# Performance work log

Measured on AMD Instinct MI355X. Metric: run time of the kernel, lower is better.

The kernel has to match this reference:

```python
import math
import jax, jax.numpy as jnp
from jax import lax
import numpy as np

D_MODEL = 1024
BATCH = 1
SEQ = 16384
DEPTH = 1

EPS = 1e-6
SSM_WIDTH = 512
SSM_GROUP = 16
SSM_GROUPS = SSM_WIDTH // SSM_GROUP
SSM_STATE = 64
DT_MIN = 1e-3
DT_MAX = 1e-1
NSA_HEADS = 8
NSA_KV_HEADS = 2
GQA_RATIO = NSA_HEADS // NSA_KV_HEADS
HEAD_DIM = 64
NSA_WIDTH = NSA_HEADS * HEAD_DIM
KV_WIDTH = NSA_KV_HEADS * HEAD_DIM
CMP_LEN = 32
CMP_STRIDE = 16
CMP_HIDDEN = 256
SLC_LEN = 64
N_SEL = 16
N_LOCAL = 2
WINDOW = 512
Q_BLOCK = 128
BIG = 1e4
REL_BUCKETS = 32
REL_MAX_DIST = 128
D_FF = -(-8 * D_MODEL // (3 * 256)) * 256

IN_SIZES = [SSM_WIDTH, NSA_WIDTH] + [KV_WIDTH] * 6 + [3 * NSA_HEADS, 2 * D_MODEL]
IN_COLS = sum(IN_SIZES)
IN_SPLITS = [int(v) for v in np.cumsum(IN_SIZES)[:-1]]


def rmsnorm(x, g):
    x32 = x.astype(jnp.float32)
    y = x32 * lax.rsqrt(jnp.mean(x32 * x32, axis=-1, keepdims=True) + EPS)
    return (y * g.astype(jnp.float32)).astype(x.dtype)


def masked_softmax(logits, mask):
    l = jnp.where(mask, logits.astype(jnp.float32), -1e30)
    m = jnp.max(l, axis=-1, keepdims=True)
    p = jnp.exp(l - m) * mask
    return p / jnp.maximum(jnp.sum(p, axis=-1, keepdims=True), 1e-30)


def t5_bucket(dist):
    n = jnp.maximum(dist, 0)
    max_exact = REL_BUCKETS // 2
    nf = jnp.maximum(n, 1).astype(jnp.float32)
    large = max_exact + (jnp.log(nf / max_exact) / math.log(REL_MAX_DIST / max_exact)
                         * (REL_BUCKETS - max_exact)).astype(jnp.int32)
    large = jnp.minimum(large, REL_BUCKETS - 1)
    return jnp.where(n < max_exact, n, large)


def head_bias(rel_bias, dist):
    b = rel_bias.astype(jnp.float32)[t5_bucket(dist)]
    b = b.reshape(dist.shape + (NSA_KV_HEADS, GQA_RATIO))
    return jnp.transpose(b, (2, 3, 0, 1))


def s5_mixer(u, a_re, a_im, log_dt, b_re, b_im, c_re, c_im, d, w_glu):
    bsz, s, _ = u.shape
    f32 = jnp.float32
    lam = lax.complex(a_re.astype(f32), a_im.astype(f32))
    dt = jnp.exp(log_dt.astype(f32))[:, None]
    lam_bar = jnp.exp(lam * dt)
    b = lax.complex(b_re.astype(f32), b_im.astype(f32))
    b_bar = ((lam_bar - 1.0) / lam)[..., None] * b
    c = lax.complex(c_re.astype(f32), c_im.astype(f32))
    ug = u.astype(f32).reshape(bsz, s, SSM_GROUPS, SSM_GROUP)
    bu = jnp.einsum("bsgc,gpc->bsgp", ug.astype(jnp.complex64), b_bar)
    a = jnp.broadcast_to(lam_bar, bu.shape)

    def combine(e1, e2):
        a1, x1 = e1
        a2, x2 = e2
        return a1 * a2, a2 * x1 + x2

    _, states = lax.associative_scan(combine, (a, bu), axis=1)
    y = jnp.einsum("bsgp,gcp->bsgc", states, c).real \
        + d.astype(f32).reshape(SSM_GROUPS, SSM_GROUP) * ug
    y = y.reshape(bsz, s, SSM_WIDTH).astype(u.dtype)
    z = jax.nn.gelu(y)
    return z * jax.nn.sigmoid(z @ w_glu)


def compress(k, pos, w1, w2):
    bsz, s = k.shape[0], k.shape[1]
    n_cmp = (s - CMP_LEN) // CMP_STRIDE + 1
    idx = np.arange(n_cmp)[:, None] * CMP_STRIDE + np.arange(CMP_LEN)[None, :]
    blocks = k[:, idx] + pos[None, None, :, None, :]
    blocks = jnp.transpose(blocks, (0, 1, 3, 2, 4)).reshape(bsz, n_cmp, NSA_KV_HEADS, CMP_LEN * HEAD_DIM)
    return jax.nn.gelu(blocks @ w1) @ w2


def nsa_mixer(q, kc, vc, ks, vs, kw, vw, gates, rel_bias):
    bsz, s = q.shape[0], q.shape[1]
    n_cmp = kc.shape[1]
    n_slc = s // SLC_LEN
    n_sel = min(N_SEL, n_slc)
    n_qblk = s // Q_BLOCK
    cmp_end = jnp.asarray(np.arange(n_cmp) * CMP_STRIDE + CMP_LEN - 1, dtype=jnp.int32)
    ratio = SLC_LEN // CMP_STRIDE
    front = CMP_LEN // CMP_STRIDE - 1
    w_ov = [float(v) for v in np.convolve(np.ones(ratio), np.ones(CMP_LEN // CMP_STRIDE))]
    back = ratio * n_slc + len(w_ov) - 1 - front - n_cmp
    ks_t = jnp.transpose(ks.reshape(bsz, n_slc, SLC_LEN, NSA_KV_HEADS, HEAD_DIM), (0, 3, 1, 2, 4))
    vs_t = jnp.transpose(vs.reshape(bsz, n_slc, SLC_LEN, NSA_KV_HEADS, HEAD_DIM), (0, 3, 1, 2, 4))
    pad_w = ((0, 0), (WINDOW, 0), (0, 0), (0, 0))
    kw_pad = jnp.pad(kw, pad_w)
    vw_pad = jnp.pad(vw, pad_w)
    tab_t = rel_bias.astype(jnp.float32).T.reshape(NSA_KV_HEADS, GQA_RATIO, REL_BUCKETS)
    bi = jnp.arange(bsz).reshape(bsz, 1, 1, 1)
    gi = jnp.arange(NSA_KV_HEADS).reshape(1, NSA_KV_HEADS, 1, 1)
    gi6 = jnp.arange(NSA_KV_HEADS).reshape(1, NSA_KV_HEADS, 1, 1, 1, 1)
    ri6 = jnp.arange(GQA_RATIO).reshape(1, 1, GQA_RATIO, 1, 1, 1)
    blk = jnp.arange(n_slc)

    def block(i):
        s0 = i * Q_BLOCK
        t = s0 + jnp.arange(Q_BLOCK)
        qb = lax.dynamic_slice_in_dim(q, s0, Q_BLOCK, axis=1)
        gb = lax.dynamic_slice_in_dim(gates, s0, Q_BLOCK, axis=1)
        dist_c = t[:, None] - cmp_end[None, :]
        logit_c = jnp.einsum("bqgrd,bngd->bgrqn", qb, kc) + head_bias(rel_bias, dist_c)
        p_c = masked_softmax(logit_c, dist_c >= 0)
        o_c = jnp.einsum("bgrqn,bngd->bqgrd", p_c.astype(vc.dtype), vc)
        imp = jnp.pad(p_c.sum(axis=2), ((0, 0), (0, 0), (0, 0), (front, back)))
        p_slc = sum(w_ov[o] * imp[..., o:o + ratio * n_slc:ratio] for o in range(len(w_ov)))
        cur = t // SLC_LEN
        valid = blk[None, :] <= cur[:, None]
        forced = valid & ((blk[None, :] == 0) | (blk[None, :] >= cur[:, None] - (N_LOCAL - 1)))
        score = jnp.where(forced, BIG, jnp.where(valid, p_slc, -BIG))
        _, sel = lax.top_k(score, n_sel)
        ks_g = ks_t[bi, gi, sel]
        vs_g = vs_t[bi, gi, sel]
        pos_s = sel[..., None] * SLC_LEN + jnp.arange(SLC_LEN)
        dist_s = t[None, None, :, None, None] - pos_s
        bias_s = tab_t[gi6, ri6, t5_bucket(dist_s)[:, :, None]]
        logit_s = jnp.einsum("bqgrd,bgqksd->bgrqks", qb, ks_g) + bias_s
        kflat = n_sel * SLC_LEN
        p_s = masked_softmax(logit_s.reshape(bsz, NSA_KV_HEADS, GQA_RATIO, Q_BLOCK, kflat),
                             (dist_s >= 0).reshape(bsz, NSA_KV_HEADS, 1, Q_BLOCK, kflat))
        o_s = jnp.einsum("bgrqk,bgqkd->bqgrd", p_s.astype(vs.dtype),
                         vs_g.reshape(bsz, NSA_KV_HEADS, Q_BLOCK, kflat, HEAD_DIM))
        kwb = lax.dynamic_slice_in_dim(kw_pad, s0, WINDOW + Q_BLOCK, axis=1)
        vwb = lax.dynamic_slice_in_dim(vw_pad, s0, WINDOW + Q_BLOCK, axis=1)
        pos_w = s0 - WINDOW + jnp.arange(WINDOW + Q_BLOCK)
        dist_w = t[:, None] - pos_w[None, :]
        mask_w = (dist_w >= 0) & (dist_w < WINDOW) & (pos_w[None, :] >= 0)
        logit_w = jnp.einsum("bqgrd,bkgd->bgrqk", qb, kwb) + head_bias(rel_bias, dist_w)
        p_w = masked_softmax(logit_w, mask_w)
        o_w = jnp.einsum("bgrqk,bkgd->bqgrd", p_w.astype(vw.dtype), vwb)
        o = gb[..., 0:1] * o_c + gb[..., 1:2] * o_s + gb[..., 2:3] * o_w
        return o.reshape(bsz, Q_BLOCK, NSA_WIDTH)

    out = lax.map(block, jnp.arange(n_qblk))
    return jnp.transpose(out, (1, 0, 2, 3)).reshape(bsz, s, NSA_WIDTH)


def setup_inputs(seed: int = 0) -> dict:
    key = jax.random.key(seed)
    ks = jax.random.split(key, 32)
    nrm = lambda k, shape, scale: jax.random.normal(k, shape, jnp.float32) * scale
    L = DEPTH
    n_idx = jnp.arange(SSM_STATE, dtype=jnp.float32)
    return {
        "x": nrm(ks[0], (BATCH, SEQ, D_MODEL), 1.0),
        "norm_mix_g": 1.0 + nrm(ks[1], (L, D_MODEL), 0.01),
        "w_in": nrm(ks[2], (L, D_MODEL, IN_COLS), D_MODEL ** -0.5),
        "ssm_a_re": -0.5 + nrm(ks[3], (L, SSM_GROUPS, SSM_STATE), 0.01),
        "ssm_a_im": math.pi * n_idx + nrm(ks[4], (L, SSM_GROUPS, SSM_STATE), 0.01),
        "ssm_log_dt": jax.random.uniform(ks[5], (L, SSM_GROUPS), jnp.float32,
                                         math.log(DT_MIN), math.log(DT_MAX)),
        "ssm_b_re": nrm(ks[6], (L, SSM_GROUPS, SSM_STATE, SSM_GROUP), (2 * SSM_GROUP) ** -0.5),
        "ssm_b_im": nrm(ks[7], (L, SSM_GROUPS, SSM_STATE, SSM_GROUP), (2 * SSM_GROUP) ** -0.5),
        "ssm_c_re": nrm(ks[8], (L, SSM_GROUPS, SSM_GROUP, SSM_STATE), SSM_STATE ** -0.5),
        "ssm_c_im": nrm(ks[9], (L, SSM_GROUPS, SSM_GROUP, SSM_STATE), SSM_STATE ** -0.5),
        "ssm_d": nrm(ks[10], (L, SSM_WIDTH), 1.0),
        "ssm_w_glu": nrm(ks[11], (L, SSM_WIDTH, SSM_WIDTH), SSM_WIDTH ** -0.5),
        "w_up_ssm": nrm(ks[12], (L, SSM_WIDTH, D_MODEL), SSM_WIDTH ** -0.5),
        "cmp_pos_k": nrm(ks[13], (L, CMP_LEN, HEAD_DIM), 0.1),
        "cmp_pos_v": nrm(ks[14], (L, CMP_LEN, HEAD_DIM), 0.1),
        "cmp_w1_k": nrm(ks[15], (L, CMP_LEN * HEAD_DIM, CMP_HIDDEN), (CMP_LEN * HEAD_DIM) ** -0.5),
        "cmp_w2_k": nrm(ks[16], (L, CMP_HIDDEN, HEAD_DIM), CMP_HIDDEN ** -0.5),
        "cmp_w1_v": nrm(ks[17], (L, CMP_LEN * HEAD_DIM, CMP_HIDDEN), (CMP_LEN * HEAD_DIM) ** -0.5),
        "cmp_w2_v": nrm(ks[18], (L, CMP_HIDDEN, HEAD_DIM), CMP_HIDDEN ** -0.5),
        "rel_bias": nrm(ks[19], (REL_BUCKETS, NSA_HEADS), 0.5),
        "w_up_nsa": nrm(ks[20], (L, NSA_WIDTH, D_MODEL), NSA_WIDTH ** -0.5),
        "w_out": nrm(ks[21], (L, D_MODEL, D_MODEL), D_MODEL ** -0.5),
        "norm_ffn_g": 1.0 + nrm(ks[22], (L, D_MODEL), 0.01),
        "w_ffn_gate": nrm(ks[23], (L, D_MODEL, D_FF), D_MODEL ** -0.5),
        "w_ffn_up": nrm(ks[24], (L, D_MODEL, D_FF), D_MODEL ** -0.5),
        "w_ffn_down": nrm(ks[25], (L, D_FF, D_MODEL), D_FF ** -0.5),
        "norm_final_g": 1.0 + nrm(ks[26], (D_MODEL,), 0.01),
    }


def reference(x, norm_mix_g, w_in, ssm_a_re, ssm_a_im, ssm_log_dt, ssm_b_re, ssm_b_im,
              ssm_c_re, ssm_c_im, ssm_d, ssm_w_glu, w_up_ssm, cmp_pos_k, cmp_pos_v,
              cmp_w1_k, cmp_w2_k, cmp_w1_v, cmp_w2_v, rel_bias, w_up_nsa, w_out,
              norm_ffn_g, w_ffn_gate, w_ffn_up, w_ffn_down, norm_final_g):
    bsz, s, _ = x.shape
    kv_shape = (bsz, s, NSA_KV_HEADS, HEAD_DIM)
    for l in range(DEPTH):
        h = rmsnorm(x, norm_mix_g[l])
# ... rest of the reference not shown
```

## Files before the change

kernel.hip:

```cpp
#include <hip/hip_runtime.h>
#include <hip/hip_cooperative_groups.h>
#include <cstdio>
#include <cstdint>
namespace cg = cooperative_groups;

#ifndef MK_N_LAUNCHES
#define MK_N_LAUNCHES 1
#endif

namespace pg8 {
#define PG8_LAS __attribute__((address_space(3)))
typedef unsigned short bf16_t;
typedef short bf16x8 __attribute__((ext_vector_type(8)));
typedef float f32x4 __attribute__((ext_vector_type(4)));
typedef unsigned u32x4 __attribute__((ext_vector_type(4)));
constexpr int BM = 256, BK = 64, HALF = 128, HTB = HALF * BK * 2, STAGE_BYTES = 8 * HTB, NXCD = 8, WGM = 8;

__host__ __device__ __forceinline__ int lds_byte(int r, int c) { const int st = (r >> 4) * 2 + (c >> 5), rr = r & 15, cc = c & 31, ob = rr * 64 + cc * 2; return st * 1024 + (ob ^ (((ob >> 9) & 1) << 5)); }
__host__ __device__ __forceinline__ void stage_rc(int b, int& R, int& C) { const int st = b / 1024, sb = b % 1024, swz = sb ^ (((sb >> 9) & 1) << 5); R = (st >> 1) * 16 + swz / 64; C = (st & 1) * 32 + (swz % 64) / 2; }
__host__ __device__ __forceinline__ int perm32(int rho) { const int n = rho >> 4, i = rho & 15; return 8 * (i >> 2) + 4 * n + (i & 3); }

struct Unit { int pm, pn, ks, seg; };
struct Gemm { const bf16_t* A; const bf16_t* Bt; int M, N, K, ld; const bf16_t* A2; const bf16_t* Bt2; };

// ... 76 lines not shown
            const bool last = (t == nt - 2);
            const char* a1 = cA + (size_t)(t + 1) * kstep;
            const char* a2 = last ? nA : cA + (size_t)(t + 2) * kstep; const char* b2 = last ? nB : cB + (size_t)(t + 2) * kstep;
            const char* a3 = a2 + kstep; const char* b3 = b2 + kstep;
            PG8_LDB(B0, 0, 0); PG8_LDB(B1, 0, 1); PG8_SCHED; PG8_LDA(At, 0, 0); PG8_STAGE(PG8_SA(1, 1), a1 + hstep, voffA);
            PG8_WAIT_V(8); PG8_WAIT_L(0); PG8_BAR; PG8_MMA(0, 0, At, B0); PG8_MMA(0, 1, At, B1); PG8_BAR; PG8_SCHED;
            PG8_LDA(At, 0, 1); PG8_STAGE(PG8_SB(0, 0), b2, voffB); PG8_STAGE(PG8_SB(0, 1), b2 + hstep, voffB); PG8_STAGE(PG8_SA(0, 0), a2, voffA);
            PG8_WAIT_V(8); PG8_WAIT_L(0); PG8_BAR; PG8_MMA(1, 0, At, B0); PG8_MMA(1, 1, At, B1); PG8_BAR; PG8_SCHED;
            PG8_LDB(B0, 1, 0); PG8_LDB(B1, 1, 1); PG8_SCHED; PG8_LDA(At, 1, 0); PG8_STAGE(PG8_SA(0, 1), a2 + hstep, voffA);
            PG8_WAIT_V(8); PG8_WAIT_L(0); PG8_BAR; PG8_MMA(0, 0, At, B0); PG8_MMA(0, 1, At, B1); PG8_BAR; PG8_SCHED;
            PG8_LDA(At, 1, 1); PG8_STAGE(PG8_SB(1, 0), b3, voffB); PG8_STAGE(PG8_SB(1, 1), b3 + hstep, voffB); PG8_STAGE(PG8_SA(1, 0), a3, voffA);
            PG8_WAIT_V(8); PG8_WAIT_L(0); PG8_BAR; PG8_MMA(1, 0, At, B0); PG8_MMA(1, 1, At, B1); PG8_BAR; PG8_SCHED;
        }
        if (wr == 0) PG8_BAR;
        E(acc, cur, wr, wc, fr, fq);
        if (!has_next) break;
        if (!nxt.seg) {
#pragma unroll
        for (int a = 0; a < 2; ++a)
#pragma unroll
            for (int b = 0; b < 2; ++b)
#pragma unroll
                for (int m = 0; m < 4; ++m)
#pragma unroll
                    for (int n = 0; n < 2; ++n) acc[a][b][m][n] = (f32x4){0.f, 0.f, 0.f, 0.f}; }
        cur = nxt; cA = nA; cB = nB; ++ui;
        if (wr == 1) PG8_BAR;
    }
    PG8_WAIT_V(0);
    PG8_BAR;
#undef PG8_SA
#undef PG8_SB
#undef PG8_STAGE
#undef PG8_LDA
#undef PG8_LDB
#undef PG8_MMA
#undef PG8_WAIT_V
#undef PG8_WAIT_L
#undef PG8_BAR
#undef PG8_SCHED
}
}

constexpr int S = 16384, DM = 1024, INC = 3864, NPJ = 4096, SSW = 512, NSW = 512, HD = 64, DFF = 2816;
constexpr int NGRP = 32, NST = 64, NCMP = 1023;
constexpr int NWAVES = 8;
constexpr int NPH = 12;
constexpr int CMP_KS = 4;
constexpr float EPS = 1e-6f;

constexpr size_t MiB = 1u << 20;
constexpr size_t WS_CTL = 0;
constexpr size_t WS_TAB = 1 * MiB;
constexpr size_t TAB_BF = 0, TAB_CF = 128 * 1024, TAB_LAM = 256 * 1024, TAB_LAM256 = 272 * 1024, TAB_POSB = 288 * 1024;
constexpr size_t WS_SSP = 1 * MiB + 512 * 1024;
constexpr size_t WS_F = 2 * MiB;
constexpr size_t WS_KVC = 3 * MiB;
constexpr size_t WS_WIN = 4 * MiB, WS_WGU = 12 * MiB, WS_WD = 23 * MiB, WS_WOUT = 29 * MiB, WS_WA = 31 * MiB, WS_WB = 32 * MiB, WS_WGLU = 33 * MiB, WS_WC1 = 34 * MiB;
constexpr size_t WS_XN = 36 * MiB;
constexpr size_t WS_Z = WS_XN, WS_ZG = WS_XN + 16 * MiB;
constexpr size_t WS_U = 68 * MiB, WS_O = WS_U;
constexpr size_t WS_Q = 84 * MiB;
constexpr size_t WS_KVH = 100 * MiB;
constexpr size_t WS_G = 124 * MiB;
constexpr size_t WS_GN = 188 * MiB;
constexpr size_t WS_MIX = 84 * MiB;
constexpr size_t WS_H = 100 * MiB;
constexpr size_t WS_VTW = 189 * MiB;
constexpr size_t WS_VTS = 193 * MiB;
constexpr size_t WS_KCB = 197 * MiB;
constexpr size_t WS_VTC = 197 * MiB + 512 * 1024;
constexpr size_t WS_PSLAB = 198 * MiB;
constexpr size_t WS_END = 254 * MiB;

constexpr int LDS_BYTES = 163840;

#define GAS __attribute__((address_space(1)))
#define LAS __attribute__((address_space(3)))
typedef unsigned short bf16;
typedef unsigned v4u __attribute__((ext_vector_type(4)));
typedef float f32x4 __attribute__((ext_vector_type(4)));
typedef float f32x2 __attribute__((ext_vector_type(2)));
typedef float f32x16 __attribute__((ext_vector_type(16)));
typedef short bf16x8 __attribute__((ext_vector_type(8)));
#define LDS_WAIT() asm volatile("s_waitcnt lgkmcnt(0)" ::: "memory")
#define VM_WAIT() asm volatile("s_waitcnt vmcnt(0)" ::: "memory")
typedef float f32x2c_t __attribute__((ext_vector_type(2))); typedef __bf16 bf16x2c_t __attribute__((ext_vector_type(2)));
__device__ __forceinline__ unsigned pk2(float lo, float hi) { f32x2c_t v = {lo, hi}; bf16x2c_t b = __builtin_convertvector(v, bf16x2c_t); return __builtin_bit_cast(unsigned, b); }
__device__ __forceinline__ unsigned f2bf(float f) { return pk2(f, 0.f) & 0xffffu; }
__device__ __forceinline__ float bf2f(bf16 v) { return __uint_as_float((unsigned)v << 16); }
using pg8::bflo; using pg8::bfhi; using pg8::sigm; using pg8::cvt_pk_bf16;
__device__ __forceinline__ float gelu_tanh(float y) {
    const float a = 0.7978845608028654f * (y + 0.044715f * y * y * y);
    const float e = __expf(2.0f * a);
    const float th = 1.0f - 2.0f * __builtin_amdgcn_rcpf(e + 1.0f);
    return 0.5f * y * (1.0f + th);
}
__device__ __forceinline__ float wave_sum(float v) {
#pragma unroll
    for (int o = 1; o < 64; o <<= 1) v += __shfl_xor(v, o);
    return v;
}
__device__ __forceinline__ float wave_max(float v) {
#pragma unroll
    for (int o = 1; o < 64; o <<= 1) v = fmaxf(v, __shfl_xor(v, o));
    return v;
}
// ... 141 lines not shown
__device__ __forceinline__ void tr_load(const TrDesc& d, float (&v)[32], int lane) {
    const int k0 = 64 * d.kb, c = 32 * d.nb + (lane & 31); const bool ok = c < d.ncols; const float* p = d.src + (size_t)(k0 + (lane >> 5)) * d.ld + c;
#pragma unroll
    for (int i = 0; i < 32; ++i) v[i] = ok ? p[(size_t)(2 * i) * d.ld] : 0.f;
    if (d.gain) {
#pragma unroll
        for (int i = 0; i < 32; ++i) v[i] *= d.gain[k0 + 2 * i + (lane >> 5)]; }
}
__device__ __forceinline__ void tr_finish(const TrDesc& d, const float (&v)[32], LAS float* scr, int lane) {
#pragma unroll
    for (int i = 0; i < 32; ++i) scr[(2 * i + (lane >> 5)) * 33 + (lane & 31)] = v[i];
    LDS_WAIT();
    const int cc = lane & 7, k0 = 64 * d.kb;
#pragma unroll
    for (int j = 0; j < 4; ++j) { const int n = (lane >> 3) + 8 * j; const LAS float* s = scr + (8 * cc) * 33 + n;
        v4u o; o.x = pk2(s[0 * 33], s[1 * 33]); o.y = pk2(s[2 * 33], s[3 * 33]); o.z = pk2(s[4 * 33], s[5 * 33]); o.w = pk2(s[6 * 33], s[7 * 33]);
        *(v4u*)(d.dst + (size_t)(d.drow + n) * d.dld + k0 + 8 * cc) = o; }
    LDS_WAIT();
}
__device__ __forceinline__ void rms_row_to_bf16(const float* xrow, const float* gain, bf16* orow, int lane) {
    const f32x4* xr = (const f32x4*)xrow + lane; const f32x4* gr = (const f32x4*)gain + lane;
    f32x4 v[4]; float s = 0.f;
#pragma unroll
    for (int j = 0; j < 4; ++j) { v[j] = xr[64 * j]; s += (v[j].x * v[j].x + v[j].y * v[j].y) + (v[j].z * v[j].z + v[j].w * v[j].w); }
    const float rstd = 1.0f / sqrtf(wave_sum(s) * (1.f / DM) + EPS);
    unsigned long long* o8 = (unsigned long long*)orow + lane;
#pragma unroll
    for (int j = 0; j < 4; ++j) { const f32x4 gq = gr[64 * j];
        o8[64 * j] = (unsigned long long)pk2(v[j].x * rstd * gq.x, v[j].y * rstd * gq.y) | ((unsigned long long)pk2(v[j].z * rstd * gq.z, v[j].w * rstd * gq.w) << 32); }
}
__device__ __forceinline__ void rms_rows2_to_bf16(const float* x0, const float* x1, const float* gain, bf16* o0, bf16* o1, int lane) {
    const f32x4* xa = (const f32x4*)x0 + lane; const f32x4* xb = (const f32x4*)x1 + lane; const f32x4* gr = (const f32x4*)gain + lane;
    f32x4 va[4], vb[4]; float sa = 0.f, sb = 0.f;
#pragma unroll
    for (int j = 0; j < 4; ++j) { va[j] = xa[64 * j]; vb[j] = xb[64 * j]; }
#pragma unroll
    for (int j = 0; j < 4; ++j) { sa += (va[j].x * va[j].x + va[j].y * va[j].y) + (va[j].z * va[j].z + va[j].w * va[j].w); sb += (vb[j].x * vb[j].x + vb[j].y * vb[j].y) + (vb[j].z * vb[j].z + vb[j].w * vb[j].w); }
    const float ra = 1.0f / sqrtf(wave_sum(sa) * (1.f / DM) + EPS), rb = 1.0f / sqrtf(wave_sum(sb) * (1.f / DM) + EPS);
    unsigned long long* pa = (unsigned long long*)o0 + lane; unsigned long long* pb = (unsigned long long*)o1 + lane;
#pragma unroll
    for (int j = 0; j < 4; ++j) { const f32x4 gq = gr[64 * j];
        pa[64 * j] = (unsigned long long)pk2(va[j].x * ra * gq.x, va[j].y * ra * gq.y) | ((unsigned long long)pk2(va[j].z * ra * gq.z, va[j].w * ra * gq.w) << 32);
        pb[64 * j] = (unsigned long long)pk2(vb[j].x * rb * gq.x, vb[j].y * rb * gq.y) | ((unsigned long long)pk2(vb[j].z * rb * gq.z, vb[j].w * rb * gq.w) << 32); }
}
__device__ __forceinline__ void rms_row_f32(float* xrow, const float* gain, int lane) {
    f32x4* xr = (f32x4*)xrow + lane; const f32x4* gr = (const f32x4*)gain + lane;
    f32x4 v[4]; float s = 0.f;
#pragma unroll
    for (int j = 0; j < 4; ++j) { v[j] = xr[64 * j]; s += (v[j].x * v[j].x + v[j].y * v[j].y) + (v[j].z * v[j].z + v[j].w * v[j].w); }
    const float rstd = 1.0f / sqrtf(wave_sum(s) * (1.f / DM) + EPS);
#pragma unroll
    for (int j = 0; j < 4; ++j) { const f32x4 gq = gr[64 * j]; xr[64 * j] = v[j] * rstd * gq; }
}
__device__ __forceinline__ void s5_tables(const Frame& F, const Args& args, int g) {
    const int lane = F.lane;
    const float* are = args.in[3]; const float* aim = args.in[4]; const float* ldt = args.in[5]; const float* bre = args.in[6]; const float* bim = args.in[7]; const float* cre = args.in[8]; const float* cim = args.in[9];
    const double dt = exp((double)ldt[g]);
    {   const int p = lane; const double ar = are[g * 64 + p], ai = aim[g * 64 + p];
        const double er = exp(ar * dt), lr = er * cos(ai * dt), li = er * sin(ai * dt);
        ((f32x2*)(F.ws + WS_TAB + TAB_LAM))[g * 64 + p] = (f32x2){(float)lr, (float)li};
        const double e2 = exp(ar * dt * 256.0), l2r = e2 * cos(ai * dt * 256.0), l2i = e2 * sin(ai * dt * 256.0);
        ((f32x2*)(F.ws + WS_TAB + TAB_LAM256))[g * 64 + p] = (f32x2){(float)l2r, (float)l2i}; }
#pragma unroll
    for (int nt = 0; nt < 4; ++nt) { const int col = 32 * nt + (lane & 31), p = col >> 1, ri = col & 1;
        const double ar = are[g * 64 + p], ai = aim[g * 64 + p];
        const double er = exp(ar * dt), lr = er * cos(ai * dt) - 1.0, li = er * sin(ai * dt);
        const double den = ar * ar + ai * ai, kr = (lr * ar + li * ai) / den, ki = (li * ar - lr * ai) / den;
        float v[8];
#pragma unroll
        for (int j = 0; j < 8; ++j) { const int c = 8 * (lane >> 5) + j; const double br = bre[(g * 64 + p) * 16 + c], bi = bim[(g * 64 + p) * 16 + c];
            v[j] = (float)(ri ? (kr * bi + ki * br) : (kr * br - ki * bi)); }
        v4u o; o.x = pk2(v[0], v[1]); o.y = pk2(v[2], v[3]); o.z = pk2(v[4], v[5]); o.w = pk2(v[6], v[7]);
        ((v4u*)(F.ws + WS_TAB + TAB_BF))[(g * 4 + nt) * 64 + lane] = o; }
#pragma unroll
    for (int ks = 0; ks < 4; ++ks) { const int ch = lane & 15; float v[8];
#pragma unroll
        for (int j = 0; j < 8; ++j) { const int k = 32 * ks + 8 * (lane >> 4) + j, p = k >> 1, ri = k & 1; v[j] = ri ? -cim[(g * 16 + ch) * 64 + p] : cre[(g * 16 + ch) * 64 + p]; }
        v4u o; o.x = pk2(v[0], v[1]); o.y = pk2(v[2], v[3]); o.z = pk2(v[4], v[5]); o.w = pk2(v[6], v[7]);
        ((v4u*)(F.ws + WS_TAB + TAB_CF))[(g * 4 + ks) * 64 + lane] = o; }
}
__device__ __forceinline__ void p0_prologue(const Frame& F, const Args& args) {
    LAS float* scr = (LAS float*)(F.lds + F.wave * 16384);
    const int gw = F.gw, NGW = F.ngw, lane = F.lane;
    if (F.wave == 0 && blockIdx.x < 32) s5_tables(F, args, (int)blockIdx.x);
    else if (F.wave == 1 && blockIdx.x < 128) {
        const int it = (int)blockIdx.x, kv = it >> 6, part = (it >> 2) & 15, cgp = it & 3;
        const float* pos = kv ? args.in[14] : args.in[13]; const float* w1 = kv ? args.in[17] : args.in[15]; float a = 0.f;
#pragma unroll 1
        for (int r0 = 128 * part; r0 < 128 * part + 128; r0 += 32) { float wv[32];
#pragma unroll
            for (int i = 0; i < 32; ++i) wv[i] = w1[(size_t)(r0 + i) * 256 + cgp * 64 + lane];
#pragma unroll
            for (int i = 0; i < 32; ++i) a += pos[r0 + i] * wv[i]; }
        ((float*)(F.ws + WS_TAB + TAB_POSB))[(kv * 16 + part) * 256 + cgp * 64 + lane] = a;
    }
    { v4u* z = (v4u*)(F.ws + WS_WIN + (size_t)3872 * 1024 * 2); const int n16 = 224 * 1024 * 2 / 16;
      for (int i = blockIdx.x * 512 + F.tid; i < n16; i += F.G * 512) z[i] = (v4u){0u, 0u, 0u, 0u}; }
    bf16* WIN = (bf16*)(F.ws + WS_WIN); bf16* WGU = (bf16*)(F.ws + WS_WGU); bf16* WD = (bf16*)(F.ws + WS_WD); bf16* WOUT = (bf16*)(F.ws + WS_WOUT);
    bf16* WA = (bf16*)(F.ws + WS_WA); bf16* WB = (bf16*)(F.ws + WS_WB); bf16* WGLU = (bf16*)(F.ws + WS_WGLU); bf16* WC1 = (bf16*)(F.ws + WS_WC1);
    constexpr int I1 = 16 * 56, I2 = 16 * 64, I3 = 16, IGLU = 8 * 16, IUP = 8 * 32, IOUT = 16 * 32, IFF = 16 * 88, IDN = 44 * 32, ICM = 16 * 8;
    constexpr int NITEMS = I1 + I2 + I3 + IGLU + 2 * IUP + IOUT + 2 * IFF + IDN + 4 * ICM;
    auto desc = [&](int it) -> TrDesc {
        int r = it;
        if (r < I1) return TrDesc{args.in[2], WIN, INC, 1792, 1024, 32 * (r % 56), r / 56, r % 56, nullptr}; r -= I1;
        if (r < I2) return TrDesc{args.in[2] + 1816, WIN, INC, 2048, 1024, 1792 + 32 * (r % 64), r / 64, r % 64, nullptr}; r -= I2;
        if (r < I3) return TrDesc{args.in[2] + 1792, WIN, INC, 24, 1024, 3840, r, 0, nullptr}; r -= I3;
        if (r < IGLU) return TrDesc{args.in[11], WGLU, 512, 512, 512, 32 * (r % 16), r / 16, r % 16, nullptr}; r -= IGLU;
        if (r < IUP) return TrDesc{args.in[12], WA, 1024, 1024, 512, 32 * (r % 32), r / 32, r % 32, nullptr}; r -= IUP;
        if (r < IUP) return TrDesc{args.in[20], WB, 1024, 1024, 512, 32 * (r % 32), r / 32, r % 32, nullptr}; r -= IUP;
        if (r < IOUT) return TrDesc{args.in[21], WOUT, 1024, 1024, 1024, 32 * (r % 32), r / 32, r % 32, nullptr}; r -= IOUT;
        if (r < IFF) { const int nb = r % 88; return TrDesc{args.in[23], WGU, DFF, DFF, 1024, (nb >> 2) * 256 + (nb & 3) * 32, r / 88, nb, args.in[22]}; } r -= IFF;
        if (r < IFF) { const int nb = r % 88; return TrDesc{args.in[24], WGU, DFF, DFF, 1024, (nb >> 2) * 256 + (nb & 3) * 32 + 128, r / 88, nb, args.in[22]}; } r -= IFF;
        if (r < IDN) return TrDesc{args.in[25], WD, 1024, 1024, DFF, 32 * (r % 32), r / 32, r % 32, nullptr}; r -= IDN;
        const int q = r / ICM, rr = r % ICM;
        return TrDesc{((q >> 1) ? args.in[17] : args.in[15]) + (size_t)(q & 1) * 1024 * 256, WC1, 256, 256, 1024, q * 256 + 32 * (rr % 8), rr / 8, rr % 8, nullptr};
    };
    if (gw < NITEMS) {
        TrDesc dc = desc(gw); float vc[32]; tr_load(dc, vc, lane);
#pragma unroll 1
        for (int it = gw; it < NITEMS; it += NGW) {
            const bool more = it + NGW < NITEMS; TrDesc dn = desc(more ? it + NGW : it); float vn[32]; tr_load(dn, vn, lane);
            tr_finish(dc, vc, scr, lane);
            dc = dn;
#pragma unroll
            for (int i = 0; i < 32; ++i) vc[i] = vn[i];
        }
    }
    bf16* XN = (bf16*)(F.ws + WS_XN);
    for (int m = gw; m < S; m += 2 * NGW) rms_rows2_to_bf16(args.in[0] + (size_t)m * DM, args.in[0] + (size_t)(m + NGW) * DM, args.in[1], XN + (size_t)m * DM, XN + (size_t)(m + NGW) * DM, lane);
}

__device__ __forceinline__ int crow(int r, int hi) { return (r & 3) + 8 * (r >> 2) + 4 * hi; }
template <bool FINAL>
__device__ __forceinline__ void s5_unit(const Frame& F, const Args& args, int c, int g, LAS unsigned char* wl, LAS unsigned char* wx) {
    const int lane = F.lane, hi = lane >> 5;
    const bf16* U = (const bf16*)(F.ws + WS_U); bf16* Z = (bf16*)(F.ws + WS_Z);
    bf16x8 bfg[4], cfg[4], ua[8];
#pragma unroll
    for (int sub = 0; sub < 8; ++sub) ua[sub] = *(const bf16x8*)(U + (size_t)(c * 256 + sub * 32 + (lane & 31)) * 512 + g * 16 + 8 * hi);
#pragma unroll
    for (int nt = 0; nt < 4; ++nt) bfg[nt] = ((const bf16x8*)(F.ws + WS_TAB + TAB_BF))[(g * 4 + nt) * 64 + lane];
    const f32x2 lam = ((const f32x2*)(F.ws + WS_TAB + TAB_LAM))[g * 64 + lane];
    f32x2* Fst = (f32x2*)(F.ws + WS_F);
    float xr = 0.f, xi = 0.f, dsk = 0.f;
    if (FINAL) {
#pragma unroll
        for (int ks = 0; ks < 4; ++ks) cfg[ks] = ((const bf16x8*)(F.ws + WS_TAB + TAB_CF))[(g * 4 + ks) * 64 + lane];
        dsk = args.in[10][g * 16 + (lane & 15)];
        const f32x2 L2 = ((const f32x2*)(F.ws + WS_TAB + TAB_LAM256))[g * 64 + lane];
#pragma unroll 1
        for (int cp0 = 0; cp0 < c; cp0 += 16) { f32x2 fb[16];
#pragma unroll
            for (int i = 0; i < 16; ++i) fb[i] = Fst[(min(cp0 + i, c - 1) * 32 + g) * 64 + lane];
#pragma unroll
            for (int i = 0; i < 16; ++i) if (cp0 + i < c) { const float nr = L2.x * xr - L2.y * xi + fb[i].x, ni = L2.x * xi + L2.y * xr + fb[i].y; xr = nr; xi = ni; } }
    }
#pragma unroll
    for (int sub = 0; sub < 8; ++sub) {
        const int t0 = c * 256 + sub * 32;
        const bf16x8 a = ua[sub];
        if (FINAL) *(LAS bf16x8*)(wx + (lane & 31) * 32 + hi * 16) = a;
#pragma unroll
        for (int nt = 0; nt < 4; ++nt) { f32x16 acc = {}; acc = __builtin_amdgcn_mfma_f32_32x32x16_bf16(a, bfg[nt], acc, 0, 0, 0);
#pragma unroll
            for (int r = 0; r < 16; ++r) ((LAS float*)wl)[crow(r, hi) * 128 + 32 * nt + (lane & 31)] = acc[r]; }
        LDS_WAIT();
        f32x2 bu[32];
#pragma unroll
        for (int tk = 0; tk < 32; ++tk) bu[tk] = ((const LAS f32x2*)wl)[tk * 64 + lane];
        LDS_WAIT();
#pragma unroll
        for (int tk = 0; tk < 32; ++tk) { const float nr = lam.x * xr - lam.y * xi + bu[tk].x, ni = lam.x * xi + lam.y * xr + bu[tk].y; xr = nr; xi = ni;
            if (FINAL) ((LAS unsigned*)wl)[tk * 128 + ((lane + 4 * tk) & 63)] = pk2(xr, xi); }
        if (FINAL) {
            LDS_WAIT();
            LAS unsigned short* zt = (LAS unsigned short*)(wx + 1024);
#pragma unroll
            for (int mt = 0; mt < 2; ++mt) { f32x4 y4 = {0.f, 0.f, 0.f, 0.f}; const int row = 16 * mt + (lane & 15);
#pragma unroll
                for (int ks = 0; ks < 4; ++ks) { const bf16x8 xa = *(const LAS bf16x8*)(wl + row * 512 + ((64 * ks + 16 * (lane >> 4) + 16 * row) & 255)); y4 = __builtin_amdgcn_mfma_f32_16x16x32_bf16(xa, cfg[ks], y4, 0, 0, 0); }
#pragma unroll
                for (int r = 0; r < 4; ++r) { const int tok = 16 * mt + 4 * (lane >> 4) + r; const float uu = bf2f(((const LAS unsigned short*)wx)[tok * 16 + (lane & 15)]);
                    zt[tok * 16 + (lane & 15)] = (unsigned short)f2bf(gelu_tanh(y4[r] + dsk * uu)); } }
            LDS_WAIT();
            *(v4u*)(Z + (size_t)(t0 + (lane >> 1)) * 512 + g * 16 + 8 * (lane & 1)) = *(const LAS v4u*)(wx + 1024 + lane * 16);
            LDS_WAIT();
        }
    }
    if (!FINAL) Fst[(c * 32 + g) * 64 + lane] = (f32x2){xr, xi};
}

__device__ __forceinline__ int krow(int s, int h, int j) { return 16 * s + 8 * (j >> 2) + 4 * h + (j & 3); }
__device__ __forceinline__ void cmp_l2_unit(const Frame& F, const Args& args, int kv, int g, int n, LAS float* hb, const LAS float* w2s) {
    const int lane = F.lane; const float* P1 = F.out;
    float o = 0.f;
    if (n < NCMP) {
        const int rt = kv * 2048 + g * 1024 + n;
        const float* posb = (const float*)(F.ws + WS_TAB + TAB_POSB) + kv * 16 * 256;
#pragma unroll
        for (int i = 0; i < 4; ++i) { const int j = lane + 64 * i; float a = 0.f;
#pragma unroll
            for (int ks = 0; ks < CMP_KS; ++ks) a += P1[((size_t)ks * 4096 + rt) * 512 + j] + P1[((size_t)ks * 4096 + rt + 1) * 512 + 256 + j];
#pragma unroll
            for (int p = 0; p < 16; ++p) a += posb[p * 256 + j];
            hb[j] = gelu_tanh(a); }
        LDS_WAIT();
#pragma unroll 8
        for (int j = 0; j < 256; ++j) o += hb[j] * w2s[j * 64 + lane];
    }
    if (kv == 0) ((bf16*)(F.ws + WS_KCB))[((size_t)g * 1024 + n) * 64 + lane] = (bf16)f2bf(o);
    else { const int grp = n >> 5, kk = n & 31, sx = kk >> 4, rem = kk & 15, hh = (rem >> 2) & 1, j = ((rem >> 3) << 2) | (rem & 3), d0 = lane >> 5, ln = hh * 32 + (lane & 31);
        ((bf16*)(F.ws + WS_VTC))[((((size_t)(g * 32 + grp) * 2 + d0) * 2 + sx) * 64 + ln) * 8 + j] = (bf16)f2bf(o); }
    LDS_WAIT();
}
__device__ __forceinline__ void vtw_item(const Frame& F, int g, int grp, LAS unsigned short* tl) {
    const int lane = F.lane, hi = lane >> 5; const bf16* V = (const bf16*)(F.ws + WS_KVH) + (size_t)(10 + g) * S * 64 + (size_t)32 * grp * 64;
#pragma unroll
    for (int e = 0; e < 4; ++e) ((LAS v4u*)tl)[lane + 64 * e] = ((const v4u*)V)[lane + 64 * e];
    LDS_WAIT();
#pragma unroll
    for (int d0 = 0; d0 < 2; ++d0)
#pragma unroll
        for (int sx = 0; sx < 2; ++sx) { unsigned w[4];
#pragma unroll
            for (int jj = 0; jj < 4; ++jj) { const unsigned a = tl[krow(sx, hi, 2 * jj) * 64 + 32 * d0 + (lane & 31)], b = tl[krow(sx, hi, 2 * jj + 1) * 64 + 32 * d0 + (lane & 31)]; w[jj] = a | (b << 16); }
            ((v4u*)(F.ws + WS_VTW))[(((size_t)(g * 512 + grp) * 2 + d0) * 2 + sx) * 64 + lane] = (v4u){w[0], w[1], w[2], w[3]}; }
    LDS_WAIT();
}
__device__ __forceinline__ int kap(int ks, int q, int j) { return 16 * (2 * ks + (j >> 2)) + 4 * q + (j & 3); }
__device__ __forceinline__ void vts_item(const Frame& F, int g, int blk, LAS unsigned short* tl) {
    const int lane = F.lane, q = lane >> 4; const bf16* V = (const bf16*)(F.ws + WS_KVH) + (size_t)(6 + g) * S * 64 + (size_t)64 * blk * 64;
#pragma unroll
    for (int e = 0; e < 8; ++e) ((LAS v4u*)tl)[lane + 64 * e] = ((const v4u*)V)[lane + 64 * e];
    LDS_WAIT();
#pragma unroll
    for (int dt = 0; dt < 4; ++dt)
#pragma unroll
        for (int ks = 0; ks < 2; ++ks) { unsigned w[4];
#pragma unroll
            for (int jj = 0; jj < 4; ++jj) { const unsigned a = tl[kap(ks, q, 2 * jj) * 64 + 16 * dt + (lane & 15)], b = tl[kap(ks, q, 2 * jj + 1) * 64 + 16 * dt + (lane & 15)]; w[jj] = a | (b << 16); }
            ((v4u*)(F.ws + WS_VTS))[(((size_t)(g * 256 + blk) * 4 + dt) * 2 + ks) * 64 + lane] = (v4u){w[0], w[1], w[2], w[3]}; }
    LDS_WAIT();
}

constexpr int AT_SC = 0;
constexpr int AT_SEL = 67584;
constexpr int AT_CNT = AT_SEL + 4096;
constexpr int AT_LIST = AT_CNT + 1024;
constexpr int AT_BT = AT_LIST + 32768;
constexpr int AT_PARK = AT_BT + 4096;
constexpr int AT_TILE = AT_PARK + 32768;
constexpr int AT_END = AT_TILE + 16384;
static_assert(AT_END <= LDS_BYTES - 64, "attention LDS map");
constexpr int PSLOTS = 832, PSLAB = 458752;
constexpr int PML_OFF = PSLOTS * 512;
constexpr int SCS = 264;
constexpr int XRN = 624;
// ... 466 lines not shown
                    for (int n = 0; n < 2; ++n) { const f32x4 b = *(const f32x4*)(base + off + bj * HALF + n * 16); acc[ai][bj][m][n] += b; const f32x4 x2 = acc[ai][bj][m][n];
                        ss += (x2[0] * x2[0] + x2[1] * x2[1]) + (x2[2] * x2[2] + x2[3] * x2[3]); }
                ss += __shfl_xor(ss, 16); ss += __shfl_xor(ss, 32);
                if (fq == 0) part[(ai * HALF + wr * 64 + m * 16 + fr) * 4 + wc] = ss; }
        asm volatile("s_waitcnt lgkmcnt(0)" ::: "memory"); __builtin_amdgcn_s_barrier(); asm volatile("" ::: "memory");
        if (threadIdx.x < 256) { const f32x4 p = *(const LAS f32x4*)(part + threadIdx.x * 4); __hip_atomic_store(&RS[(size_t)(u.pm * BM + threadIdx.x) * 4 + u.pn], (p[0] + p[1]) + (p[2] + p[3]), __ATOMIC_RELAXED, __HIP_MEMORY_SCOPE_AGENT); }
        asm volatile("s_waitcnt vmcnt(0)" ::: "memory"); __builtin_amdgcn_s_barrier();
        if (threadIdx.x == 0) { xb_add(&ctl[3840 + u.pm], 1u); XB_SPIN(xb_ld(&ctl[3840 + u.pm]) < 4u, ctl); }
        asm volatile("s_waitcnt vmcnt(0) lgkmcnt(0)" ::: "memory"); __builtin_amdgcn_s_barrier(); asm volatile("" ::: "memory");
#pragma unroll
        for (int ai = 0; ai < 2; ++ai)
#pragma unroll
            for (int m = 0; m < 4; ++m) { const int row = row0 + ai * HALF + m * 16; const size_t off = (size_t)row * 1024 + col0;
                float rs[4];
#pragma unroll
                for (int k = 0; k < 4; ++k) rs[k] = __hip_atomic_load(&RS[(size_t)row * 4 + k], __ATOMIC_RELAXED, __HIP_MEMORY_SCOPE_AGENT);
                const float rstd = 1.0f / sqrtf(((rs[0] + rs[1]) + (rs[2] + rs[3])) * (1.f / 1024.f) + 1e-6f);
#pragma unroll
                for (int bj = 0; bj < 2; ++bj)
#pragma unroll
                    for (int n = 0; n < 2; ++n) { const f32x4 gq = *(const f32x4*)(gain + col0 + bj * HALF + n * 16); *(f32x4*)(out + off + bj * HALF + n * 16) = acc[ai][bj][m][n] * rstd * gq; } }
    }
};

__global__ void __launch_bounds__(NWAVES * 64, 2) mk_fwd(Args args) {
    extern __shared__ __attribute__((aligned(16))) unsigned char lds_raw[];
    Frame F;
    F.lds = (LAS unsigned char*)lds_raw;
#define REFRESH() do { int t_ = threadIdx.x; asm volatile("" : "+v"(t_)); F.tid = t_; F.lane = t_ & 63; F.wave = __builtin_amdgcn_readfirstlane(t_ >> 6); F.gw = blockIdx.x * NWAVES + F.wave; } while (0)
    F.G = gridDim.x; F.ngw = F.G * NWAVES; REFRESH();
    F.out = args.out; F.ws = args.ws;
    const int lo = args.ph_lo, hi = args.ph_hi;
#define IN(k) (lo <= (k) && (k) < hi)
#ifndef USE_CG_SYNC
#define USE_CG_SYNC 0
#endif
    volatile LAS unsigned* bst = (volatile LAS unsigned*)(F.lds + LDS_BYTES - 64);
    if (F.tid < 16) bst[F.tid] = 0u;
    __syncthreads();
    XcdBarrier gbar; gbar.bar = (unsigned*)(F.ws + WS_CTL); gbar.x = 0; gbar.st = bst;
    if (!USE_CG_SYNC && hi - lo > 1) gbar = xcd_barrier_post((unsigned*)(F.ws + WS_CTL), bst);
#define SEAM(k) do { if (IN(k) && IN((k) + 1)) { if (USE_CG_SYNC) cg::this_grid().sync(); else xcd_barrier(gbar); } } while (0)
    unsigned char* ws = F.ws;
    if (IN(0)) { REFRESH(); p0_prologue(F, args); }
    SEAM(0);
    if (IN(1)) { REFRESH();
        pg8::Gemm g{(const bf16*)(ws + WS_XN), (const bf16*)(ws + WS_WIN), S, NPJ, 1024, 1024}; pg8::StaticOrder So; So.init(S, NPJ, F.G, (int)blockIdx.x);
        EpiProj E{(bf16*)(ws + WS_U), (bf16*)(ws + WS_Q), (bf16*)(ws + WS_KVH), (bf16*)(ws + WS_G), (bf16*)(ws + WS_GN)};
        pg8::gemm_phase<EpiProj, pg8::StaticOrder>(F.lds, g, So, E);
    }
    SEAM(1);
    if (IN(2)) { REFRESH();
        for (int u = F.gw; u < 64 * 32; u += F.ngw) s5_unit<false>(F, args, u >> 5, u & 31, F.lds + F.wave * 16384, F.lds + 131072 + F.wave * 2048);
        __syncthreads();
        pg8::Gemm g{(const bf16*)(ws + WS_KVH), (const bf16*)(ws + WS_WC1), 4096, 1024, 1024 / CMP_KS, 1024}; pg8::CmpOrder So{F.G, (int)blockIdx.x, CMP_KS};
        EpiCmp E{F.out};
        pg8::gemm_phase<EpiCmp, pg8::CmpOrder>(F.lds, g, So, E);
    }
    SEAM(2);
    if (IN(3)) { REFRESH();
        for (int u = F.gw; u < 64 * 32; u += F.ngw) s5_unit<true>(F, args, u >> 5, u & 31, F.lds + F.wave * 16384, F.lds + 131072 + F.wave * 2048);
        for (int u0 = 0; u0 < 4 * 1024; u0 += F.ngw) { const int u = u0 + F.gw; const int kvb = (u0 + (int)blockIdx.x * NWAVES) >> 11;
            __syncthreads();
            { const float* w2 = kvb ? args.in[18] : args.in[16]; LAS f32x4* wd = (LAS f32x4*)(F.lds + 8 * 2048); for (int e = F.tid; e < 256 * 64 / 4; e += NWAVES * 64) wd[e] = ((const f32x4*)w2)[e]; }
            __syncthreads();
            if (u < 4 * 1024) { const int kvg = u >> 10, n = u & 1023; cmp_l2_unit(F, args, kvg >> 1, kvg & 1, n, (LAS float*)(F.lds + F.wave * 2048), (const LAS float*)(F.lds + 8 * 2048)); } }
        __syncthreads();
        for (int u = F.gw; u < 2 * 512; u += F.ngw) vtw_item(F, u >> 9, u & 511, (LAS unsigned short*)(F.lds + 81920 + F.wave * 8192));
        for (int u = F.gw; u < 2 * 256; u += F.ngw) vts_item(F, u >> 8, u & 255, (LAS unsigned short*)(F.lds + 81920 + F.wave * 8192));
    }
    SEAM(3);
    if (IN(4)) { REFRESH();
        for (int u = blockIdx.x; u < 256; u += F.G) {
#pragma unroll 1
            for (int g = 0; g < 2; ++g) { const int ta = ((u & 7) << 5) | (u >> 3);
                const int tile = g ? 255 - ta : ta;
                const unsigned soff = (unsigned)__builtin_amdgcn_readfirstlane((int)((blockIdx.x & 127u) * (unsigned)PSLAB));
                attn_tile(F, ws, args.in[19], tile, g, soff); } }
    }
    SEAM(4);
    if (IN(5)) { REFRESH();
        pg8::Gemm g{(const bf16*)(ws + WS_Z), (const bf16*)(ws + WS_WGLU), S, 512, 512, 512}; pg8::StaticOrder So; So.init(S, 512, F.G, (int)blockIdx.x);
        EpiGlu E{(const bf16*)(ws + WS_Z), (bf16*)(ws + WS_ZG)};
        pg8::gemm_phase<EpiGlu, pg8::StaticOrder>(F.lds, g, So, E);
    }
    SEAM(5);
    if (IN(6)) { REFRESH();
        pg8::TwoSegOrder So; So.init(S, 1024, F.G, (int)blockIdx.x);
        pg8::Gemm g{(const bf16*)(ws + WS_ZG), (const bf16*)(ws + WS_WA), S, 1024, 512, 512, (const bf16*)(ws + WS_O), (const bf16*)(ws + WS_WB)}; EpiMix2 E{(const bf16*)(ws + WS_G), (bf16*)(ws + WS_MIX)};
        pg8::gemm_phase<EpiMix2, pg8::TwoSegOrder>(F.lds, g, So, E);
    }
    SEAM(6);
    if (IN(7)) { REFRESH();
        pg8::Gemm g{(const bf16*)(ws + WS_MIX), (const bf16*)(ws + WS_WOUT), S, 1024, 1024, 1024}; pg8::StaticOrder So; So.init(S, 1024, F.G, (int)blockIdx.x);
        EpiResNorm E{args.in[0], F.out, (bf16*)(ws + WS_XN), (float*)(ws + WS_SSP), (LAS float*)(F.lds + pg8::STAGE_BYTES)};
        pg8::gemm_phase<EpiResNorm, pg8::StaticOrder>(F.lds, g, So, E);
    }
    SEAM(7);
    if (IN(9)) { REFRESH();
        pg8::Gemm g{(const bf16*)(ws + WS_XN), (const bf16*)(ws + WS_WGU), S, 2 * DFF, 1024, 1024}; pg8::StaticOrder So; So.init(S, 2 * DFF, F.G, (int)blockIdx.x);
        EpiFfn E{(bf16*)(ws + WS_H), (const float*)(ws + WS_SSP)};
        pg8::gemm_phase<EpiFfn, pg8::StaticOrder>(F.lds, g, So, E);
    }
    SEAM(9);
    const bool fuse_final = (F.G == 256) && IN(10) && IN(11);
    if (IN(10)) { REFRESH();
        pg8::Gemm g{(const bf16*)(ws + WS_H), (const bf16*)(ws + WS_WD), S, 1024, DFF, DFF}; pg8::StaticOrder So; So.init(S, 1024, F.G, (int)blockIdx.x);
        if (fuse_final) { EpiResFinal E{F.out, F.out, args.in[26], (float*)(ws + WS_SSP), (unsigned*)(ws + WS_CTL), (LAS float*)(F.lds + pg8::STAGE_BYTES)}; pg8::gemm_phase<EpiResFinal, pg8::StaticOrder>(F.lds, g, So, E); }
        else { EpiRes E{F.out, F.out}; pg8::gemm_phase<EpiRes, pg8::StaticOrder>(F.lds, g, So, E); }
    }
    if (!fuse_final) {
    SEAM(10);
    if (IN(11)) { REFRESH(); for (int m = F.gw; m < S; m += F.ngw) rms_row_f32(F.out + (size_t)m * DM, args.in[26], F.lane); }
    }
#undef IN
#undef SEAM
}

extern "C" void kernel_launch(void* const* d_in, const int* in_sizes, int n_in, void* d_out, int out_size, void* d_ws, size_t ws_size, hipStream_t stream) {
// ... 25 lines not shown
```

Before: 1.006 ms.

## Spread prologue table work across more waves and pre-reduce position bias

The S5 table computation is split into six parts across 192 blocks instead of 32 single waves, and the positional-bias partial dot products are cut into 512 finer items spread over two waves per block. One block pre-sums the 64 positional partials into a single vector during phase 2, so the compression second layer adds one value instead of sixteen. Both compression W2 matrices are staged in LDS once, which removes the per-iteration barriers and reloads in the cmp_l2 loop. The risks are a larger LDS footprint and the extra serial reduction placed on the last block.

```diff
diff --git a/kernel.hip b/kernel.hip
--- a/kernel.hip
+++ b/kernel.hip
@@ -152,7 +152,7 @@
 constexpr size_t MiB = 1u << 20;
 constexpr size_t WS_CTL = 0;
 constexpr size_t WS_TAB = 1 * MiB;
-constexpr size_t TAB_BF = 0, TAB_CF = 128 * 1024, TAB_LAM = 256 * 1024, TAB_LAM256 = 272 * 1024, TAB_POSB = 288 * 1024;
+constexpr size_t TAB_BF = 0, TAB_CF = 128 * 1024, TAB_LAM = 256 * 1024, TAB_LAM256 = 272 * 1024, TAB_POSB = 288 * 1024, TAB_POSBS = 420 * 1024;
 constexpr size_t WS_SSP = 1 * MiB + 512 * 1024;
 constexpr size_t WS_F = 2 * MiB;
 constexpr size_t WS_KVC = 3 * MiB;
@@ -400,17 +400,16 @@
 #pragma unroll
     for (int j = 0; j < 4; ++j) { const f32x4 gq = gr[64 * j]; xr[64 * j] = v[j] * rstd * gq; }
 }
-__device__ __forceinline__ void s5_tables(const Frame& F, const Args& args, int g) {
+__device__ __forceinline__ void s5_tables(const Frame& F, const Args& args, int g, int part) {
     const int lane = F.lane;
     const float* are = args.in[3]; const float* aim = args.in[4]; const float* ldt = args.in[5]; const float* bre = args.in[6]; const float* bim = args.in[7]; const float* cre = args.in[8]; const float* cim = args.in[9];
     const double dt = exp((double)ldt[g]);
-    {   const int p = lane; const double ar = are[g * 64 + p], ai = aim[g * 64 + p];
+    if (part == 0) {   const int p = lane; const double ar = are[g * 64 + p], ai = aim[g * 64 + p];
         const double er = exp(ar * dt), lr = er * cos(ai * dt), li = er * sin(ai * dt);
         ((f32x2*)(F.ws + WS_TAB + TAB_LAM))[g * 64 + p] = (f32x2){(float)lr, (float)li};
         const double e2 = exp(ar * dt * 256.0), l2r = e2 * cos(ai * dt * 256.0), l2i = e2 * sin(ai * dt * 256.0);
         ((f32x2*)(F.ws + WS_TAB + TAB_LAM256))[g * 64 + p] = (f32x2){(float)l2r, (float)l2i}; }
-#pragma unroll
-    for (int nt = 0; nt < 4; ++nt) { const int col = 32 * nt + (lane & 31), p = col >> 1, ri = col & 1;
+    if (part >= 1 && part <= 4) { const int nt = part - 1; const int col = 32 * nt + (lane & 31), p = col >> 1, ri = col & 1;
         const double ar = are[g * 64 + p], ai = aim[g * 64 + p];
         const double er = exp(ar * dt), lr = er * cos(ai * dt) - 1.0, li = er * sin(ai * dt);
         const double den = ar * ar + ai * ai, kr = (lr * ar + li * ai) / den, ki = (li * ar - lr * ai) / den;
@@ -420,6 +419,7 @@
             v[j] = (float)(ri ? (kr * bi + ki * br) : (kr * br - ki * bi)); }
         v4u o; o.x = pk2(v[0], v[1]); o.y = pk2(v[2], v[3]); o.z = pk2(v[4], v[5]); o.w = pk2(v[6], v[7]);
         ((v4u*)(F.ws + WS_TAB + TAB_BF))[(g * 4 + nt) * 64 + lane] = o; }
+    if (part == 5)
 #pragma unroll
     for (int ks = 0; ks < 4; ++ks) { const int ch = lane & 15; float v[8];
 #pragma unroll
@@ -430,17 +430,15 @@
 __device__ __forceinline__ void p0_prologue(const Frame& F, const Args& args) {
     LAS float* scr = (LAS float*)(F.lds + F.wave * 16384);
     const int gw = F.gw, NGW = F.ngw, lane = F.lane;
-    if (F.wave == 0 && blockIdx.x < 32) s5_tables(F, args, (int)blockIdx.x);
-    else if (F.wave == 1 && blockIdx.x < 128) {
-        const int it = (int)blockIdx.x, kv = it >> 6, part = (it >> 2) & 15, cgp = it & 3;
-        const float* pos = kv ? args.in[14] : args.in[13]; const float* w1 = kv ? args.in[17] : args.in[15]; float a = 0.f;
-#pragma unroll 1
-        for (int r0 = 128 * part; r0 < 128 * part + 128; r0 += 32) { float wv[32];
+    if (F.wave == 0 && blockIdx.x < 192) s5_tables(F, args, (int)blockIdx.x & 31, (int)blockIdx.x >> 5);
+    else if (F.wave == 1 || F.wave == 2) {
+        for (int it = (int)blockIdx.x * 2 + (F.wave - 1); it < 512; it += F.G * 2) { const int kv = it >> 8, part = (it >> 2) & 63, cgp = it & 3;
+            const float* pos = kv ? args.in[14] : args.in[13]; const float* w1 = kv ? args.in[17] : args.in[15]; float a = 0.f; const int r0 = 32 * part; float wv[32];
 #pragma unroll
             for (int i = 0; i < 32; ++i) wv[i] = w1[(size_t)(r0 + i) * 256 + cgp * 64 + lane];
 #pragma unroll
-            for (int i = 0; i < 32; ++i) a += pos[r0 + i] * wv[i]; }
-        ((float*)(F.ws + WS_TAB + TAB_POSB))[(kv * 16 + part) * 256 + cgp * 64 + lane] = a;
+            for (int i = 0; i < 32; ++i) a += pos[r0 + i] * wv[i];
+            ((float*)(F.ws + WS_TAB + TAB_POSB))[(kv * 64 + part) * 256 + cgp * 64 + lane] = a; }
     }
     { v4u* z = (v4u*)(F.ws + WS_WIN + (size_t)3872 * 1024 * 2); const int n16 = 224 * 1024 * 2 / 16;
       for (int i = blockIdx.x * 512 + F.tid; i < n16; i += F.G * 512) z[i] = (v4u){0u, 0u, 0u, 0u}; }
@@ -544,13 +542,12 @@
     float o = 0.f;
     if (n < NCMP) {
         const int rt = kv * 2048 + g * 1024 + n;
-        const float* posb = (const float*)(F.ws + WS_TAB + TAB_POSB) + kv * 16 * 256;
+        const float* posb = (const float*)(F.ws + WS_TAB + TAB_POSBS) + kv * 256;
 #pragma unroll
         for (int i = 0; i < 4; ++i) { const int j = lane + 64 * i; float a = 0.f;
 #pragma unroll
             for (int ks = 0; ks < CMP_KS; ++ks) a += P1[((size_t)ks * 4096 + rt) * 512 + j] + P1[((size_t)ks * 4096 + rt + 1) * 512 + 256 + j];
-#pragma unroll
-            for (int p = 0; p < 16; ++p) a += posb[p * 256 + j];
+            a += posb[j];
             hb[j] = gelu_tanh(a); }
         LDS_WAIT();
 #pragma unroll 8
@@ -1123,6 +1120,10 @@
     SEAM(1);
     if (IN(2)) { REFRESH();
         for (int u = F.gw; u < 64 * 32; u += F.ngw) s5_unit<false>(F, args, u >> 5, u & 31, F.lds + F.wave * 16384, F.lds + 131072 + F.wave * 2048);
+        if (blockIdx.x == F.G - 1) { const float* pp = (const float*)(ws + WS_TAB + TAB_POSB) + (F.tid >> 8) * 64 * 256 + (F.tid & 255); float a = 0.f;
+#pragma unroll 16
+            for (int p = 0; p < 64; ++p) a += pp[p * 256];
+            ((float*)(ws + WS_TAB + TAB_POSBS))[F.tid] = a; }
         __syncthreads();
         pg8::Gemm g{(const bf16*)(ws + WS_KVH), (const bf16*)(ws + WS_WC1), 4096, 1024, 1024 / CMP_KS, 1024}; pg8::CmpOrder So{F.G, (int)blockIdx.x, CMP_KS};
         EpiCmp E{F.out};
@@ -1131,11 +1132,11 @@
     SEAM(2);
     if (IN(3)) { REFRESH();
         for (int u = F.gw; u < 64 * 32; u += F.ngw) s5_unit<true>(F, args, u >> 5, u & 31, F.lds + F.wave * 16384, F.lds + 131072 + F.wave * 2048);
-        for (int u0 = 0; u0 < 4 * 1024; u0 += F.ngw) { const int u = u0 + F.gw; const int kvb = (u0 + (int)blockIdx.x * NWAVES) >> 11;
-            __syncthreads();
-            { const float* w2 = kvb ? args.in[18] : args.in[16]; LAS f32x4* wd = (LAS f32x4*)(F.lds + 8 * 2048); for (int e = F.tid; e < 256 * 64 / 4; e += NWAVES * 64) wd[e] = ((const f32x4*)w2)[e]; }
-            __syncthreads();
-            if (u < 4 * 1024) { const int kvg = u >> 10, n = u & 1023; cmp_l2_unit(F, args, kvg >> 1, kvg & 1, n, (LAS float*)(F.lds + F.wave * 2048), (const LAS float*)(F.lds + 8 * 2048)); } }
+        __syncthreads();
+        {   LAS f32x4* wd = (LAS f32x4*)(F.lds + 8 * 2048);
+            for (int e = F.tid; e < 256 * 64 / 4; e += NWAVES * 64) { wd[e] = ((const f32x4*)args.in[16])[e]; wd[256 * 64 / 4 + e] = ((const f32x4*)args.in[18])[e]; } }
+        __syncthreads();
+        for (int u = F.gw; u < 4 * 1024; u += F.ngw) { const int kvg = u >> 10, n = u & 1023; cmp_l2_unit(F, args, kvg >> 1, kvg & 1, n, (LAS float*)(F.lds + F.wave * 2048), (const LAS float*)(F.lds + 8 * 2048) + (kvg >> 1) * 256 * 64); }
         __syncthreads();
         for (int u = F.gw; u < 2 * 512; u += F.ngw) vtw_item(F, u >> 9, u & 511, (LAS unsigned short*)(F.lds + 81920 + F.wave * 8192));
         for (int u = F.gw; u < 2 * 256; u += F.ngw) vts_item(F, u >> 8, u & 255, (LAS unsigned short*)(F.lds + 81920 + F.wave * 8192));
```

After: 989.8 us. No clear change (-1.6%).
